# Kernel tuning notes

Hardware: AMD Instinct MI355X
Metric: run time of the kernel (lower is better)

## Reference

```python
import math
import jax, jax.numpy as jnp
from jax import lax

D_MODEL = 1024
BATCH = 2
SEQ = 8192
DEPTH = 2

N_EVEN = (DEPTH + 1) // 2
N_ODD = DEPTH // 2

SSD_HEADS = 16
SSD_HEAD_DIM = 64
SSD_INNER = SSD_HEADS * SSD_HEAD_DIM
SSD_GROUPS = 2
SSD_STATE = 128
SSD_CHUNK = 128
SSD_CONV_DIM = SSD_INNER + 2 * SSD_GROUPS * SSD_STATE
CONV_WIDTH = 4
LRU_HEADS = 16
LRU_WIDTH = D_MODEL
LRU_BLOCK = LRU_WIDTH // LRU_HEADS
LRU_C = 8.0
IN_SPLITS = (SSD_INNER,
             SSD_INNER + SSD_CONV_DIM,
             SSD_INNER + SSD_CONV_DIM + SSD_HEADS,
             SSD_INNER + SSD_CONV_DIM + SSD_HEADS + LRU_WIDTH)
IN_COLS = IN_SPLITS[-1] + LRU_WIDTH
MIX_WIDTH = SSD_INNER + LRU_WIDTH
DIFF_HEADS = 8
DIFF_HEAD_DIM = 64
ROPE_DIM = DIFF_HEAD_DIM // 4
ROPE_THETA = 500000.0
Q_BLOCK = 128
D_FF = 4 * D_MODEL
ALPHA = (2 * DEPTH) ** 0.25
BETA = (8 * DEPTH) ** -0.25
EPS = 1e-5


def layer_norm(x, g, b):
    xf = x.astype(jnp.float32)
    mu = jnp.mean(xf, axis=-1, keepdims=True)
    var = jnp.mean(jnp.square(xf - mu), axis=-1, keepdims=True)
    return ((xf - mu) * lax.rsqrt(var + EPS)).astype(x.dtype) * g + b


def rms_normalize(x):
    xf = x.astype(jnp.float32)
    return (xf * lax.rsqrt(jnp.mean(jnp.square(xf), axis=-1, keepdims=True) + EPS)).astype(x.dtype)


def causal_conv(x, w, b):
    y = lax.conv_general_dilated(x, w[:, None, :], window_strides=(1,),
                                 padding=[(CONV_WIDTH - 1, 0)],
                                 dimension_numbers=('NWC', 'WIO', 'NWC'),
                                 feature_group_count=x.shape[-1])
    return y + b


def ssd_chunked(x, dt, a, bmat, cmat):
    bsz, s, h, p = x.shape
    g, n = bmat.shape[-2], bmat.shape[-1]
    r = h // g
    nc, l = s // SSD_CHUNK, SSD_CHUNK
    xdt = (x * dt[..., None]).reshape(bsz, nc, l, g, r, p)
    adt = (dt * a).reshape(bsz, nc, l, g, r).transpose(0, 3, 4, 1, 2)
    bc = bmat.reshape(bsz, nc, l, g, n)
    cc = cmat.reshape(bsz, nc, l, g, n)
    a_cum = jnp.cumsum(adt, axis=-1)
    causal = jnp.tril(jnp.ones((l, l), dtype=bool))
    seg = a_cum[..., :, None] - a_cum[..., None, :]
    decay = jnp.exp(jnp.where(causal, seg, -jnp.inf))
    cb = jnp.einsum('bclgn,bcsgn->bgcls', cc, bc)
    y_diag = jnp.einsum('bgcls,bgrcls,bcsgrp->bclgrp', cb, decay, xdt)
    decay_states = jnp.exp(a_cum[..., -1:] - a_cum)
    states = jnp.einsum('bcsgn,bgrcs,bcsgrp->bcgrpn', bc, decay_states, xdt)
    chunk_decay = jnp.exp(a_cum[..., -1])

    def step(hs, inp):
        st, dec = inp
        return dec[..., None, None] * hs + st, hs

    h0 = jnp.zeros(states.shape[:1] + states.shape[2:], states.dtype)
    _, prev = lax.scan(step, h0, (jnp.moveaxis(states, 1, 0), jnp.moveaxis(chunk_decay, 3, 0)))
    prev = jnp.moveaxis(prev, 0, 1)
    y_off = jnp.einsum('bclgn,bcgrpn,bgrcl->bclgrp', cc, prev, jnp.exp(a_cum))
    return (y_diag + y_off).reshape(bsz, s, h, p)


def rg_lru(x, w_a, b_a, w_x, b_x, lam):
    bsz, s, _ = x.shape
    xb = x.reshape(bsz, s, LRU_HEADS, LRU_BLOCK)
    r = jax.nn.sigmoid(jnp.einsum('bshi,hij->bshj', xb, w_a) + b_a).reshape(bsz, s, LRU_WIDTH)
    i = jax.nn.sigmoid(jnp.einsum('bshi,hij->bshj', xb, w_x) + b_x).reshape(bsz, s, LRU_WIDTH)
    log_a = (-LRU_C * r * jax.nn.softplus(-lam)).astype(jnp.float32)
    a = jnp.exp(log_a)
    mult = jnp.sqrt(jnp.maximum(-jnp.expm1(2.0 * log_a), 0.0))
    u = mult * (i * x).astype(jnp.float32)

    def combine(c1, c2):
        a1, b1 = c1
        a2, b2 = c2
        return a1 * a2, a2 * b1 + b2

    _, hs = lax.associative_scan(combine, (a, u), axis=1)
    return hs.astype(x.dtype)


def ssd_lru_mixer(x, w_in, ssm_conv_w, ssm_conv_b, dt_bias, a_log, d_skip, ssm_norm_w,
                  lru_conv_w, lru_conv_b, lru_w_a, lru_b_a, lru_w_x, lru_b_x, lru_lambda, w_out):
    bsz, s, _ = x.shape
    proj = x @ w_in
    z, xbc, dt_raw, gate_lru, x_lru = jnp.split(proj, IN_SPLITS, axis=-1)
    xbc = jax.nn.silu(causal_conv(xbc, ssm_conv_w, ssm_conv_b))
    xs, bm, cm = jnp.split(xbc, (SSD_INNER, SSD_INNER + SSD_GROUPS * SSD_STATE), axis=-1)
    dt = jax.nn.softplus(dt_raw + dt_bias)
    a = -jnp.exp(a_log)
    xh = xs.reshape(bsz, s, SSD_HEADS, SSD_HEAD_DIM)
    y = ssd_chunked(xh, dt, a, bm.reshape(bsz, s, SSD_GROUPS, SSD_STATE),
                    cm.reshape(bsz, s, SSD_GROUPS, SSD_STATE))
    y = (y + d_skip[:, None] * xh).reshape(bsz, s, SSD_INNER) * jax.nn.silu(z)
    y_a = rms_normalize(y.reshape(bsz, s, SSD_GROUPS, SSD_INNER // SSD_GROUPS)).reshape(bsz, s, SSD_INNER) * ssm_norm_w
    xl = causal_conv(x_lru, lru_conv_w, lru_conv_b)
    y_b = rg_lru(xl, lru_w_a, lru_b_a, lru_w_x, lru_b_x, lru_lambda) * jax.nn.gelu(gate_lru)
    return jnp.concatenate([y_a, y_b], axis=-1) @ w_out


def partial_rope(t, cos, sin):
    half = ROPE_DIM // 2
    t1, t2, rest = t[..., :half], t[..., half:ROPE_DIM], t[..., ROPE_DIM:]
    return jnp.concatenate([t1 * cos - t2 * sin, t2 * cos + t1 * sin, rest], axis=-1)


def diff_attention(x, positions, w_qkv, lq1, lk1, lq2, lk2, subln_w, w_out, lambda_init):
    bsz, s, _ = x.shape
    q, k, v = jnp.split(x @ w_qkv, 3, axis=-1)
    q = q.reshape(bsz, s, DIFF_HEADS, 2, DIFF_HEAD_DIM)
    k = k.reshape(bsz, s, DIFF_HEADS, 2, DIFF_HEAD_DIM)
    v = v.reshape(bsz, s, DIFF_HEADS, 2 * DIFF_HEAD_DIM)
    inv_freq = ROPE_THETA ** (-jnp.arange(0, ROPE_DIM, 2, dtype=jnp.float32) / ROPE_DIM)
    ang = positions.astype(jnp.float32)[..., None] * inv_freq
    cos = jnp.cos(ang)[:, :, None, None, :].astype(x.dtype)
    sin = jnp.sin(ang)[:, :, None, None, :].astype(x.dtype)
    q = partial_rope(q, cos, sin) * (DIFF_HEAD_DIM ** -0.5)
    k = partial_rope(k, cos, sin)
    lam = (jnp.exp(jnp.sum(lq1.astype(jnp.float32) * lk1.astype(jnp.float32)))
           - jnp.exp(jnp.sum(lq2.astype(jnp.float32) * lk2.astype(jnp.float32))) + lambda_init)
    nb = s // Q_BLOCK
    qb = q.reshape(bsz, nb, Q_BLOCK, DIFF_HEADS, 2, DIFF_HEAD_DIM).transpose(1, 0, 2, 3, 4, 5)
    key_pos = jnp.arange(s)

    def attend(args):
        qblk, start = args
        sc = jnp.einsum('bqhcd,bkhcd->bhcqk', qblk, k).astype(jnp.float32)
        qpos = start + jnp.arange(Q_BLOCK)
        sc = jnp.where(key_pos[None, :] <= qpos[:, None], sc, -jnp.inf)
        p = jax.nn.softmax(sc, axis=-1)
        attn = p[:, :, 0] - lam * p[:, :, 1]
        return jnp.einsum('bhqk,bkhe->bqhe', attn.astype(v.dtype), v)

    o = lax.map(attend, (qb, jnp.arange(nb) * Q_BLOCK))
    o = o.transpose(1, 0, 2, 3, 4).reshape(bsz, s, DIFF_HEADS, 2 * DIFF_HEAD_DIM)
    o = rms_normalize(o) * subln_w * (1.0 - lambda_init)
    return o.reshape(bsz, s, DIFF_HEADS * 2 * DIFF_HEAD_DIM) @ w_out


def sq_relu_mlp(x, w1, w2):
    return jnp.square(jax.nn.relu(x @ w1)) @ w2


def setup_inputs(seed: int = 0) -> dict:
    key = jax.random.key(seed)
    ks = jax.random.split(key, 40)

    def nrm(k, shape, scale):
        return jax.random.normal(k, shape, jnp.float32) * scale

    x = jax.random.normal(ks[0], (BATCH, SEQ, D_MODEL), jnp.float32)
    positions = jnp.broadcast_to(jnp.arange(SEQ, dtype=jnp.int32), (BATCH, SEQ))
    dt0 = jnp.exp(jax.random.uniform(ks[4], (N_EVEN, SSD_HEADS), jnp.float32,
                                     math.log(1e-3), math.log(1e-1)))
    lru_p = jax.random.uniform(ks[14], (N_EVEN, LRU_WIDTH), jnp.float32, 0.9, 0.999) ** (1.0 / LRU_C)
    return {
        "x": x,
        "positions": positions,
        "ssm_w_in": nrm(ks[1], (N_EVEN, D_MODEL, IN_COLS), D_MODEL ** -0.5),
        "ssm_conv_w": nrm(ks[2], (N_EVEN, CONV_WIDTH, SSD_CONV_DIM), CONV_WIDTH ** -0.5),
        "ssm_conv_b": nrm(ks[3], (N_EVEN, SSD_CONV_DIM), 0.02),
        "ssm_dt_bias": dt0 + jnp.log(-jnp.expm1(-dt0)),
        "ssm_a_log": jnp.log(jax.random.uniform(ks[5], (N_EVEN, SSD_HEADS), jnp.float32, 1.0, 16.0)),
        "ssm_d": 1.0 + nrm(ks[6], (N_EVEN, SSD_HEADS), 0.02),
        "ssm_norm_w": 1.0 + nrm(ks[7], (N_EVEN, SSD_INNER), 0.02),
        "lru_conv_w": nrm(ks[8], (N_EVEN, CONV_WIDTH, LRU_WIDTH), CONV_WIDTH ** -0.5),
        "lru_conv_b": nrm(ks[9], (N_EVEN, LRU_WIDTH), 0.02),
        "lru_w_a": nrm(ks[10], (N_EVEN, LRU_HEADS, LRU_BLOCK, LRU_BLOCK), LRU_BLOCK ** -0.5),
        "lru_b_a": nrm(ks[11], (N_EVEN, LRU_HEADS, LRU_BLOCK), 0.02),
        "lru_w_x": nrm(ks[12], (N_EVEN, LRU_HEADS, LRU_BLOCK, LRU_BLOCK), LRU_BLOCK ** -0.5),
        "lru_b_x": nrm(ks[13], (N_EVEN, LRU_HEADS, LRU_BLOCK), 0.02),
        "lru_lambda": jnp.log(lru_p) - jnp.log1p(-lru_p),
        "mix_w_out": nrm(ks[15], (N_EVEN, MIX_WIDTH, D_MODEL), BETA * MIX_WIDTH ** -0.5),
        "attn_w_qkv": nrm(ks[16], (N_ODD, D_MODEL, 3 * DIFF_HEADS * 2 * DIFF_HEAD_DIM), D_MODEL ** -0.5),
        "attn_lq1": nrm(ks[17], (N_ODD, DIFF_HEAD_DIM), 0.1),
        "attn_lk1": nrm(ks[18], (N_ODD, DIFF_HEAD_DIM), 0.1),
        "attn_lq2": nrm(ks[19], (N_ODD, DIFF_HEAD_DIM), 0.1),
        "attn_lk2": nrm(ks[20], (N_ODD, DIFF_HEAD_DIM), 0.1),
        "attn_subln_w": 1.0 + nrm(ks[21], (N_ODD, 2 * DIFF_HEAD_DIM), 0.02),
        "attn_w_out": nrm(ks[22], (N_ODD, DIFF_HEADS * 2 * DIFF_HEAD_DIM, D_MODEL),
                          BETA * (DIFF_HEADS * 2 * DIFF_HEAD_DIM) ** -0.5),
        "ln1_g": 1.0 + nrm(ks[23], (DEPTH, D_MODEL), 0.02),
        "ln1_b": nrm(ks[24], (DEPTH, D_MODEL), 0.02),
        "ff_w1": nrm(ks[25], (DEPTH, D_MODEL, D_FF), D_MODEL ** -0.5),
        "ff_w2": nrm(ks[26], (DEPTH, D_FF, D_MODEL), BETA * D_FF ** -0.5),
        "ln2_g": 1.0 + nrm(ks[27], (DEPTH, D_MODEL), 0.02),
        "ln2_b": nrm(ks[28], (DEPTH, D_MODEL), 0.02),
    }


def reference(x, positions, ssm_w_in, ssm_conv_w, ssm_conv_b, ssm_dt_bias, ssm_a_log, ssm_d,
              ssm_norm_w, lru_conv_w, lru_conv_b, lru_w_a, lru_b_a, lru_w_x, lru_b_x, lru_lambda,
              mix_w_out, attn_w_qkv, attn_lq1, attn_lk1, attn_lq2, attn_lk2, attn_subln_w,
              attn_w_out, ln1_g, ln1_b, ff_w1, ff_w2, ln2_g, ln2_b):
    for layer in range(DEPTH):
        i = layer // 2
        if layer % 2 == 0:
            mix = ssd_lru_mixer(x, ssm_w_in[i], ssm_conv_w[i], ssm_conv_b[i], ssm_dt_bias[i],
                                ssm_a_log[i], ssm_d[i], ssm_norm_w[i], lru_conv_w[i], lru_conv_b[i],
# ... rest of the reference not shown
```

## Files before the change

### kernel.hip

```cpp
#include <hip/hip_runtime.h>
#include <hip/hip_cooperative_groups.h>
#include <cstdio>
#include <cstdint>
#include <cmath>
namespace cg = cooperative_groups;
namespace pg8 {
#define PG8_LAS __attribute__((address_space(3)))
typedef unsigned short bf16_t;
typedef short bf16x8 __attribute__((ext_vector_type(8)));
typedef float f32x4 __attribute__((ext_vector_type(4)));
typedef unsigned u32x4 __attribute__((ext_vector_type(4)));
constexpr int BM = 256, BK = 64, HALF = 128, HTB = HALF * BK * 2  , STAGE_BYTES = 8 * HTB, NXCD = 8, WGM = 8;

__host__ __device__ __forceinline__ int lds_byte(int r, int c) { const int st = (r >> 4) * 2 + (c >> 5), rr = r & 15, cc = c & 31, ob = rr * 64 + cc * 2; return st * 1024 + (ob ^ (((ob >> 9) & 1) << 5)); }
__host__ __device__ __forceinline__ void stage_rc(int b, int& R, int& C) { const int st = b / 1024, sb = b % 1024, swz = sb ^ (((sb >> 9) & 1) << 5); R = (st >> 1) * 16 + swz / 64; C = (st & 1) * 32 + (swz % 64) / 2; }
__host__ __device__ __forceinline__ int perm32(int rho) { const int n = rho >> 4, i = rho & 15; return 8 * (i >> 2) + 4 * n + (i & 3); }

struct Unit { int pm, pn; };
struct Gemm { const bf16_t* A; const bf16_t* Bt; int M, N, K; };

struct StaticOrder {
    int nM, nN, nwg, G, c;
    __host__ __device__ void init(int M, int N, int G_, int c_) { nM = M / BM; nN = N / BM; nwg = nM * nN; G = G_; c = c_; }
    __host__ __device__ bool next(int i, Unit& u) const {
// ... 117 lines not shown
    PG8_BAR;
    if constexpr (Epi::AFTER_DRAIN) { E.fused(acc, cur, wr, wc, fr, fq, lds, wid, lane); S.done(cur); }
#undef PG8_SA
#undef PG8_SB
#undef PG8_STAGE
#undef PG8_LDA
#undef PG8_LDB
#undef PG8_MMA
#undef PG8_WAIT_V
#undef PG8_WAIT_L
#undef PG8_BAR
#undef PG8_SCHED
}
}

typedef unsigned short u16;
typedef short bf16x8 __attribute__((ext_vector_type(8)));
typedef short bf16x4 __attribute__((ext_vector_type(4)));
typedef float f32x4 __attribute__((ext_vector_type(4)));
typedef float f32x2 __attribute__((ext_vector_type(2)));
typedef float f32x16 __attribute__((ext_vector_type(16)));
typedef unsigned u32x4 __attribute__((ext_vector_type(4)));
typedef unsigned u32x2 __attribute__((ext_vector_type(2)));

constexpr int SEQ = 8192, NB = 2, T = NB * SEQ, D = 1024, FF = 4096;
constexpr int NIN = 4864;
constexpr int IN_COLS = 4624;
constexpr float ALPHA = 1.41421356237f, LN_EPS = 1e-5f;
constexpr float LAMBDA_INIT = 0.35550906759f;
constexpr float QSCALE = 0.125f * 1.4426950408889634f;
constexpr size_t MiB = 1u << 20;
constexpr size_t WS_WIN = 0;
constexpr size_t WS_WOUT = WS_WIN + (size_t)NIN * D * 2;
constexpr size_t WS_W1 = WS_WOUT + (size_t)D * 2048 * 2;
constexpr size_t WS_W2 = WS_W1 + 2 * (size_t)FF * D * 2;
constexpr size_t WS_WQKV = WS_W2 + 2 * (size_t)FF * D * 2;
constexpr size_t WS_WAO = WS_WQKV + (size_t)3072 * D * 2;
constexpr size_t WS_WEND = WS_WAO + (size_t)D * D * 2;
static_assert(WS_WEND <= 54 * MiB, "weights");
constexpr size_t WS_DT = 54 * MiB;
constexpr size_t WS_ROPE = 55 * MiB;
constexpr size_t WS_CDEC = 56 * MiB;
constexpr size_t WS_LCA = 56 * MiB + 65536;
constexpr size_t WS_LCH = WS_LCA + 524288;
constexpr size_t WS_ZG = 58 * MiB;
constexpr size_t WS_XBC = 122 * MiB;
constexpr size_t WS_XL = 170 * MiB;
constexpr size_t WS_XB = 202 * MiB;
constexpr size_t WS_END = 234 * MiB;
constexpr size_t WS_H = 58 * MiB;
constexpr size_t WS_QK = 58 * MiB;
constexpr size_t WS_VT = 122 * MiB;
constexpr size_t WS_O = 154 * MiB;
constexpr int LDS_BYTES = 147456;

struct Params { const float* in[30]; float* out; unsigned char* ws; };

__device__ __forceinline__ unsigned f2bf(float f) { unsigned u = __builtin_bit_cast(unsigned, f); return (u + 0x7fffu + ((u >> 16) & 1u)) >> 16; }
__device__ __forceinline__ unsigned pk2(float lo, float hi) { return f2bf(lo) | (f2bf(hi) << 16); }
__device__ __forceinline__ float bf2f(unsigned v) { return __builtin_bit_cast(float, v << 16); }
__device__ __forceinline__ float bflo(unsigned w) { return __builtin_bit_cast(float, w << 16); }
__device__ __forceinline__ float bfhi(unsigned w) { return __builtin_bit_cast(float, w & 0xffff0000u); }
__device__ __forceinline__ int crow(int r, int hi) { return (r & 3) + 8 * (r >> 2) + 4 * hi; }
__device__ __forceinline__ f32x16 mfma32(bf16x8 a, bf16x8 b, f32x16 c) { return __builtin_amdgcn_mfma_f32_32x32x16_bf16(a, b, c, 0, 0, 0); }
__device__ __forceinline__ float softplusf(float x) { return x > 20.f ? x : log1pf(expf(x)); }
__device__ __forceinline__ float sigmoidf(float x) { return 1.f / (1.f + expf(-x)); }
__device__ __forceinline__ float fexp(float x) { return __builtin_amdgcn_exp2f(x * 1.4426950408889634f); }
__device__ __forceinline__ int opaque_tid() { int t = threadIdx.x; asm volatile("" : "+v"(t)); return t; }
__device__ __forceinline__ f32x16 zero16() { f32x16 z; for (int i = 0; i < 16; ++i) z[i] = 0.f; return z; }

template <int MODE> struct Epi {
    static constexpr bool PERM = true, AFTER_DRAIN = false;
    u16* o0; u16* o1; u16* o2; float* f0; const float* base; int ldc;
    __device__ __forceinline__ void operator()(const pg8::f32x4 (&acc)[2][2][4][2], const pg8::Unit& u, int wr, int wc, int fr, int fq) const {
#pragma unroll
        for (int ai = 0; ai < 2; ++ai)
#pragma unroll
            for (int m = 0; m < 4; ++m) {
                const int row = u.pm * 256 + ai * 128 + wr * 64 + m * 16 + fr;
#pragma unroll
                for (int bj = 0; bj < 2; ++bj) {
                    const int col0 = u.pn * 256 + bj * 128 + wc * 32 + 8 * fq;
                    f32x4 v0 = acc[ai][bj][m][0], v1 = acc[ai][bj][m][1];
                    if (MODE == 0) {
                        u16* dst;
                        if (u.pn < 8) dst = o0 + (size_t)row * 2048 + col0;
                        else if (u.pn < 14) dst = o1 + (size_t)row * 1536 + (col0 - 2048);
                        else if (u.pn < 18) dst = o2 + (size_t)row * 1024 + (col0 - 3584);
                        else { if (col0 < 4624) { float* d = f0 + (size_t)row * 16 + (col0 - 4608); *(f32x4*)d = v0; *(f32x4*)(d + 4) = v1; } continue; }
                        u32x4 w; w.x = pk2(v0[0], v0[1]); w.y = pk2(v0[2], v0[3]); w.z = pk2(v1[0], v1[1]); w.w = pk2(v1[2], v1[3]);
                        *(u32x4*)dst = w;
                    } else if (MODE == 1) {
                        const float* bs = base + (size_t)row * 1024 + col0; float* o = f0 + (size_t)row * 1024 + col0;
                        const f32x4 b0 = *(const f32x4*)bs, b1 = *(const f32x4*)(bs + 4);
                        *(f32x4*)o = b0 * ALPHA + v0; *(f32x4*)(o + 4) = b1 * ALPHA + v1;
                    } else if (MODE == 2) {
#pragma unroll
                        for (int i = 0; i < 4; ++i) { float a = fmaxf(v0[i], 0.f), b = fmaxf(v1[i], 0.f); v0[i] = a * a; v1[i] = b * b; }
                        u32x4 w; w.x = pk2(v0[0], v0[1]); w.y = pk2(v0[2], v0[3]); w.z = pk2(v1[0], v1[1]); w.w = pk2(v1[2], v1[3]);
                        *(u32x4*)(o0 + (size_t)row * ldc + col0) = w;
                    } else if (MODE == 3) {
                        if ((wc & 1) == 0) {
                            f32x4 p0, p1;
#pragma unroll
                            for (int i = 0; i < 4; ++i) { p0[i] = __shfl_xor(v0[i], 16); p1[i] = __shfl_xor(v1[i], 16); }
                            if (fq < 2) {
                                const float* rp = base + (size_t)row * 16;
// ... 142 lines not shown
    } else {
#pragma unroll
        for (int j = 0; j < ROWS; ++j) { u32x4 wv; wv.x = pk2(out[j][0], out[j][1]); wv.y = pk2(out[j][2], out[j][3]); wv.z = pk2(out[j][4], out[j][5]); wv.w = pk2(out[j][6], out[j][7]);
            *(u32x4*)(dst + (size_t)(rg * ROWS + j) * RS + ch * 16) = wv; }
    }
}

constexpr int R272 = 272;
__device__ __forceinline__ void ssd_dt_acum(const Params& P, float* s_dt, float* s_ac, int tok0, int g, int tid) {
    const float* dtraw = (const float*)(P.ws + WS_DT);
#pragma unroll
    for (int i = 0; i < 2; ++i) { const int idx = tid + 512 * i, hh = idx >> 7, l = idx & 127, hd = g * 8 + hh;
        s_dt[idx] = softplusf(dtraw[(size_t)(tok0 + l) * 16 + hd] + P.in[5][hd]); }
    __syncthreads();
#pragma unroll
    for (int i = 0; i < 2; ++i) { const int idx = tid + 512 * i, hh = idx >> 7, l = idx & 127, hd = g * 8 + hh;
        const float a = -expf(P.in[6][hd]); float s = 0.f;
        for (int q = 0; q <= l; ++q) s += s_dt[hh * 128 + q] * a;
        s_ac[idx] = s; }
    __syncthreads();
}

__device__ __forceinline__ void ssd_A_unit(const Params& P, unsigned char* lds, int b, int c, int g) {
    const int tid = opaque_tid(), lane = tid & 63, r32 = lane & 31, hi = lane >> 5, w = tid >> 6;
    unsigned char* BT = lds; unsigned char* XsT = lds + 34816;
    float* s_dt = (float*)(lds + 52224); float* s_ac = (float*)(lds + 56320); float* s_rs = (float*)(lds + 60416);
    const int tok0 = b * SEQ + c * 128;
    const u16* XBC = (const u16*)(P.ws + WS_XBC);
    ssd_dt_acum(P, s_dt, s_ac, tok0, g, tid);
    conv_tile<16, 4, true, true>(XBC, 1536, 1024 + g * 128, P.in[3], P.in[4], 1536, (size_t)b * SEQ, c * 128, BT, R272, nullptr, tid);
    for (int hh = 0; hh < 8; ++hh) {
        const int hd = g * 8 + hh;
        __syncthreads();
        if (tid < 128) s_rs[tid] = s_dt[hh * 128 + tid] * expf(s_ac[hh * 128 + 127] - s_ac[hh * 128 + tid]);
        __syncthreads();
        conv_tile<8, 2, true, true>(XBC, 1536, hd * 64, P.in[3], P.in[4], 1536, (size_t)b * SEQ, c * 128, XsT, R272, s_rs, tid);
        __syncthreads();
        const int mi = w >> 2, ni = w & 3;
        f32x16 acc = zero16();
#pragma unroll
        for (int k0 = 0; k0 < 8; ++k0) {
            const bf16x8 a = *(const bf16x8*)(XsT + (32 * mi + r32) * R272 + (16 * k0 + 8 * hi) * 2);
            const bf16x8 bb = *(const bf16x8*)(BT + (32 * ni + r32) * R272 + (16 * k0 + 8 * hi) * 2);
            acc = mfma32(a, bb, acc);
        }
        float* sp = P.out + ((size_t)(b * 64 + c) * 16 + hd) * 8192;
#pragma unroll
        for (int r = 0; r < 16; ++r) sp[(32 * mi + crow(r, hi)) * 128 + 32 * ni + r32] = acc[r];
        if (tid == 0) ((float*)(P.ws + WS_CDEC))[(b * 64 + c) * 16 + hd] = expf(s_ac[hh * 128 + 127]);
    }
    __syncthreads();
}

__device__ __forceinline__ void ssd_C_unit(const Params& P, unsigned char* lds, int b, int c, int g) {
    const int tid = opaque_tid(), lane = tid & 63, r32 = lane & 31, hi = lane >> 5, w = tid >> 6;
    unsigned char* Cs = lds; unsigned char* Ms = lds + 34816; unsigned char* Ps = lds + 69632; unsigned char* Xt = lds + 87040;
    float* s_dt = (float*)(lds + 104448); float* s_ac = (float*)(lds + 108544); float* s_ssq = (float*)(lds + 112640);
    const int tok0 = b * SEQ + c * 128;
    const u16* XBC = (const u16*)(P.ws + WS_XBC); u16* ZG = (u16*)(P.ws + WS_ZG);
    if (tid < 128) s_ssq[tid] = 0.f;
    ssd_dt_acum(P, s_dt, s_ac, tok0, g, tid);
    conv_tile<16, 4, true, false>(XBC, 1536, 1280 + g * 128, P.in[3], P.in[4], 1536, (size_t)b * SEQ, c * 128, Cs, R272, nullptr, tid);
    conv_tile<16, 4, true, false>(XBC, 1536, 1024 + g * 128, P.in[3], P.in[4], 1536, (size_t)b * SEQ, c * 128, Ms, R272, nullptr, tid);
    __syncthreads();
    const int mi = w >> 1, nib = (w & 1) * 2;
    f32x16 cb[2];
#pragma unroll
    for (int t2 = 0; t2 < 2; ++t2) { const int ni = nib + t2; cb[t2] = zero16();
        if (ni <= mi) {
#pragma unroll
            for (int k0 = 0; k0 < 8; ++k0) {
                const bf16x8 a = *(const bf16x8*)(Cs + (32 * mi + r32) * R272 + (16 * k0 + 8 * hi) * 2);
                const bf16x8 bb = *(const bf16x8*)(Ms + (32 * ni + r32) * R272 + (16 * k0 + 8 * hi) * 2);
                cb[t2] = mfma32(a, bb, cb[t2]);
            } } }
    __syncthreads();
    unsigned cbp[2][8];
#pragma unroll
    for (int t2 = 0; t2 < 2; ++t2)
#pragma unroll
        for (int r = 0; r < 8; ++r) cbp[t2][r] = pk2(cb[t2][2 * r], cb[t2][2 * r + 1]);
    const int pt = w & 1;
#pragma unroll 1
    for (int hh = 0; hh < 8; ++hh) {
        const int hd = g * 8 + hh;
#pragma unroll
        for (int t2 = 0; t2 < 2; ++t2) { const int ni = nib + t2; const int s = 32 * ni + r32; const float acs = s_ac[hh * 128 + s], dts = s_dt[hh * 128 + s];
#pragma unroll
            for (int r = 0; r < 16; ++r) { const int l = 32 * mi + crow(r, hi);
                const float cbv = (r & 1) ? bfhi(cbp[t2][r >> 1]) : bflo(cbp[t2][r >> 1]);
                float v = 0.f; if (s <= l) v = cbv * fexp(s_ac[hh * 128 + l] - acs) * dts;
                *(u16*)(Ms + l * R272 + s * 2) = (u16)f2bf(v); } }
        conv_tile<8, 2, true, true>(XBC, 1536, hd * 64, P.in[3], P.in[4], 1536, (size_t)b * SEQ, c * 128, Xt, R272, nullptr, tid);
        { const float* sp = P.out + ((size_t)(b * 64 + c) * 16 + hd) * 8192;
#pragma unroll
            for (int i = 0; i < 4; ++i) { const int idx4 = tid + 512 * i, p = idx4 >> 5, n4 = (idx4 & 31) * 4; const f32x4 v = *(const f32x4*)(sp + p * 128 + n4);
                u32x2 wv; wv.x = pk2(v.x, v.y); wv.y = pk2(v.z, v.w); *(u32x2*)(Ps + p * R272 + n4 * 2) = wv; } }
        __syncthreads();
        f32x16 acc = zero16();
#pragma unroll
        for (int k0 = 0; k0 < 8; ++k0) {
            const bf16x8 a = *(const bf16x8*)(Cs + (32 * mi + r32) * R272 + (16 * k0 + 8 * hi) * 2);
            const bf16x8 bb = *(const bf16x8*)(Ps + (32 * pt + r32) * R272 + (16 * k0 + 8 * hi) * 2);
            acc = mfma32(a, bb, acc);
        }
#pragma unroll
        for (int r = 0; r < 16; ++r) acc[r] *= fexp(s_ac[hh * 128 + 32 * mi + crow(r, hi)]);
#pragma unroll
        for (int k0 = 0; k0 < 8; ++k0) {
            if (16 * k0 <= 32 * mi + 31) {
                const bf16x8 a = *(const bf16x8*)(Ms + (32 * mi + r32) * R272 + (16 * k0 + 8 * hi) * 2);
                const bf16x8 bb = *(const bf16x8*)(Xt + (32 * pt + r32) * R272 + (16 * k0 + 8 * hi) * 2);
                acc = mfma32(a, bb, acc);
            } }
        const float dsk = P.in[7][hd]; const int p = 32 * pt + r32;
#pragma unroll
        for (int r = 0; r < 16; ++r) { const int l = 32 * mi + crow(r, hi);
            const float xv = bf2f(*(const u16*)(Xt + p * R272 + l * 2));
            const float y = acc[r] + dsk * xv;
            u16* zp = ZG + (size_t)(tok0 + l) * 2048 + hd * 64 + p;
            const float z = bf2f(*zp);
            const unsigned ygb = f2bf(y * z / (1.f + fexp(-z)));
            *zp = (u16)ygb;
            const float ygf = bf2f(ygb);
            float sq = ygf * ygf;
            sq += __shfl_xor(sq, 1); sq += __shfl_xor(sq, 2); sq += __shfl_xor(sq, 4); sq += __shfl_xor(sq, 8); sq += __shfl_xor(sq, 16);
            if (r32 == 0) atomicAdd(&s_ssq[l], sq); }
        __syncthreads();
    }
    float rs[16];
#pragma unroll
    for (int r = 0; r < 16; ++r) rs[r] = 1.f / sqrtf(s_ssq[32 * mi + crow(r, hi)] * (1.f / 512.f) + LN_EPS);
#pragma unroll 1
    for (int hh = 0; hh < 8; ++hh) { const int hd = g * 8 + hh, p = 32 * pt + r32; const float nw = P.in[8][hd * 64 + p];
#pragma unroll
        for (int r = 0; r < 16; ++r) { const int l = 32 * mi + crow(r, hi); u16* zp = ZG + (size_t)(tok0 + l) * 2048 + hd * 64 + p;
            const float yv = bf2f(*(volatile u16*)zp);
            *zp = (u16)f2bf(yv * rs[r] * nw); } }
    __syncthreads();
}

template <bool PHASE_C>
__device__ __forceinline__ void lru_unit(const Params& P, unsigned char* lds, int b, int c, int h) {
    const int tid = opaque_tid(), lane = tid & 63, r32 = lane & 31, hi = lane >> 5, w = tid >> 6;
    unsigned char* Xs = lds; unsigned char* WaT = lds + 18432; unsigned char* WxT = lds + 27648;
    float* af = (float*)(lds + 36864); float* uf = (float*)(lds + 69632); float* segA = (float*)(lds + 102400); float* segH = (float*)(lds + 104448);
    const int tok0 = b * SEQ + c * 128;
    const u16* XL = (const u16*)(P.ws + WS_XL); u16* ZG = (u16*)(P.ws + WS_ZG);
    conv_tile<8, 2, false, false>(XL, 1024, h * 64, P.in[9], P.in[10], 1024, (size_t)b * SEQ, c * 128, Xs, 144, nullptr, tid);
    { const int i = tid >> 3, j0 = (tid & 7) * 8;
        const float* wa = P.in[11] + (size_t)h * 4096 + i * 64 + j0; const float* wx = P.in[13] + (size_t)h * 4096 + i * 64 + j0;
#pragma unroll
        for (int e4 = 0; e4 < 2; ++e4) { const f32x4 va = *(const f32x4*)(wa + 4 * e4), vx = *(const f32x4*)(wx + 4 * e4);
#pragma unroll
            for (int e = 0; e < 4; ++e) { *(u16*)(WaT + (j0 + 4 * e4 + e) * 144 + i * 2) = (u16)f2bf(va[e]); *(u16*)(WxT + (j0 + 4 * e4 + e) * 144 + i * 2) = (u16)f2bf(vx[e]); } } }
    __syncthreads();
    {
        const int mi = w >> 1, ni = w & 1;
        f32x16 accA = zero16(), accX = zero16();
#pragma unroll
        for (int k0 = 0; k0 < 4; ++k0) {
            const bf16x8 a = *(const bf16x8*)(Xs + (32 * mi + r32) * 144 + (16 * k0 + 8 * hi) * 2);
            const bf16x8 ba = *(const bf16x8*)(WaT + (32 * ni + r32) * 144 + (16 * k0 + 8 * hi) * 2);
            const bf16x8 bx = *(const bf16x8*)(WxT + (32 * ni + r32) * 144 + (16 * k0 + 8 * hi) * 2);
            accA = mfma32(a, ba, accA); accX = mfma32(a, bx, accX);
        }
        const int j = 32 * ni + r32, chn = h * 64 + j;
        const float ba_ = P.in[12][chn], bx_ = P.in[14][chn], sp = softplusf(-P.in[15][chn]);
#pragma unroll
        for (int r = 0; r < 16; ++r) { const int l = 32 * mi + crow(r, hi);
            const float rg = sigmoidf(accA[r] + ba_), ig = sigmoidf(accX[r] + bx_);
            const float la = -8.0f * rg * sp; const float a = expf(la); const float mult = sqrtf(fmaxf(-expm1f(2.f * la), 0.f));
            const float xl = bf2f(*(const u16*)(Xs + l * 144 + j * 2));
            af[l * 64 + j] = a; uf[l * 64 + j] = mult * (ig * xl); }
    }
    __syncthreads();
    const int j = tid & 63, seg = tid >> 6, chn = h * 64 + j;
    float Pp = 1.f, hl = 0.f;
#pragma unroll
    for (int i = 0; i < 16; ++i) { const int l = seg * 16 + i; const float a = af[l * 64 + j]; hl = a * hl + uf[l * 64 + j]; Pp *= a;
        if (PHASE_C) { uf[l * 64 + j] = hl; af[l * 64 + j] = Pp; } }
    segA[seg * 64 + j] = Pp; segH[seg * 64 + j] = hl;
    __syncthreads();
    float cin = PHASE_C ? ((const float*)(P.ws + WS_LCH))[(size_t)(b * 64 + c) * 1024 + chn] : 0.f;
    float At = 1.f;
    for (int s = 0; s < seg; ++s) { const float a = segA[s * 64 + j]; cin = a * cin + segH[s * 64 + j]; At *= a; }
    if (!PHASE_C) {
        if (seg == 7) { ((float*)(P.ws + WS_LCA))[(size_t)(b * 64 + c) * 1024 + chn] = At * Pp; ((float*)(P.ws + WS_LCH))[(size_t)(b * 64 + c) * 1024 + chn] = Pp * cin + hl; }
    } else {
#pragma unroll
        for (int i = 0; i < 16; ++i) { const int l = seg * 16 + i; const float hv = uf[l * 64 + j] + af[l * 64 + j] * cin;
            u16* gp = ZG + (size_t)(tok0 + l) * 2048 + 1024 + chn; const float gt = bf2f(*gp);
            const float u_ = 0.7978845608028654f * (gt + 0.044715f * gt * gt * gt); const float th = 1.f - 2.f / (1.f + expf(2.f * u_));
            *gp = (u16)f2bf(hv * 0.5f * gt * (1.f + th)); }
    }
    __syncthreads();
}

__device__ __forceinline__ void scan_phase(const Params& P) {
    const int gtid = blockIdx.x * 512 + opaque_tid(), NT_ = gridDim.x * 512;
    float* st = P.out; const float* cdec = (const float*)(P.ws + WS_CDEC);
    for (int e2 = gtid; e2 < 2 * 16 * 4096; e2 += NT_) {
        const int bh = e2 >> 12, b = bh >> 4, h = bh & 15, off = (e2 & 4095) * 2;
        f32x2 prev = (f32x2){0.f, 0.f};
        for (int c0 = 0; c0 < 64; c0 += 8) {
            f32x2 tmp[8]; float dec[8];
#pragma unroll
            for (int q = 0; q < 8; ++q) { tmp[q] = *(const f32x2*)(st + ((size_t)(b * 64 + c0 + q) * 16 + h) * 8192 + off); dec[q] = cdec[(b * 64 + c0 + q) * 16 + h]; }
#pragma unroll
            for (int q = 0; q < 8; ++q) { *(f32x2*)(st + ((size_t)(b * 64 + c0 + q) * 16 + h) * 8192 + off) = prev; prev = prev * dec[q] + tmp[q]; }
        }
    }
    if (gtid < 2048) {
        const int b = gtid >> 10, chn = gtid & 1023; float hin = 0.f;
        const float* cA = (const float*)(P.ws + WS_LCA); float* cH = (float*)(P.ws + WS_LCH);
        for (int c0 = 0; c0 < 64; c0 += 8) {
            float A_[8], H_[8];
#pragma unroll
            for (int q = 0; q < 8; ++q) { A_[q] = cA[(size_t)(b * 64 + c0 + q) * 1024 + chn]; H_[q] = cH[(size_t)(b * 64 + c0 + q) * 1024 + chn]; }
#pragma unroll
            for (int q = 0; q < 8; ++q) { cH[(size_t)(b * 64 + c0 + q) * 1024 + chn] = hin; hin = A_[q] * hin + H_[q]; }
        }
    }
}

namespace att {
constexpr int KROW = 272, VROW = 136, KBYTES = 64 * KROW, VBYTES = 128 * VROW, BUF = KBYTES + VBYTES;
__device__ __forceinline__ void attn_unit(unsigned char* lds, const u16* QK, const u16* Vt, u16* O, const float* subln, float lam, int b, int h, int qb) {
    const int tid = opaque_tid(), lane = tid & 63, r32 = lane & 31, hi = lane >> 5, w = tid >> 6, qg = w >> 1, c = w & 1;
    const int q0 = qb * 128, qw = q0 + 32 * qg;
    const size_t rowbase = (size_t)b * SEQ;
    bf16x8 qf[4];
    { const u16* qp = QK + (rowbase + qw + r32) * 2048 + h * 128 + c * 64 + 8 * hi;
#pragma unroll
      for (int d0 = 0; d0 < 4; ++d0) qf[d0] = *(const bf16x8*)(qp + d0 * 16); }
    f32x16 o[4];
#pragma unroll
    for (int dt = 0; dt < 4; ++dt) o[dt] = zero16();
    float mrun = -1e30f, lrun = 0.f;
    const int NT = 2 * (qb + 1);
    const int krow = tid >> 4, kch = tid & 15, vrow = tid >> 3, vch = tid & 7;
    const u16* kg = QK + (rowbase + krow) * 2048 + 1024 + h * 128 + kch * 8;
    const u16* vg = Vt + (size_t)(h * 128 + vrow) * T + rowbase + vch * 8;
    u32x4 kr[2], vr[2];
#define ATT_LOAD(t) do { kr[0] = *(const u32x4*)(kg + (size_t)(t) * 64 * 2048); kr[1] = *(const u32x4*)(kg + (size_t)(t) * 64 * 2048 + 32 * 2048); \
// ... 47 lines not shown
#pragma unroll
                for (int s = 0; s < 4; ++s) {
                    const unsigned char* ap = vb + (32 * dt + r32) * VROW + (16 * s + 4 * hi) * 2;
                    const u32x2 lo = *(const u32x2*)ap, hi2 = *(const u32x2*)(ap + 16);
                    const bf16x8 vf = __builtin_bit_cast(bf16x8, (u32x4){lo.x, lo.y, hi2.x, hi2.y});
                    o[dt] = mfma32(vf, pb[s], o[dt]);
                }
        }
        if (t + 1 < NT) ATT_STORE(lds + ((t + 1) & 1) * BUF);
        __syncthreads();
    }
#undef ATT_LOAD
#undef ATT_STORE
    const float lt = lrun + __shfl_xor(lrun, 32);
    float* xb = (float*)lds + qg * 4096;
    if (c == 1) { const float inv = lam / lt;
#pragma unroll
        for (int dt = 0; dt < 4; ++dt)
#pragma unroll
            for (int r = 0; r < 16; ++r) xb[(32 * dt + crow(r, hi)) * 32 + r32] = o[dt][r] * inv; }
    __syncthreads();
    if (c == 0) {
        const float inv = 1.f / lt; float ssq = 0.f;
#pragma unroll
        for (int dt = 0; dt < 4; ++dt)
#pragma unroll
            for (int r = 0; r < 16; ++r) { const float v = o[dt][r] * inv - xb[(32 * dt + crow(r, hi)) * 32 + r32]; o[dt][r] = v; ssq += v * v; }
        ssq += __shfl_xor(ssq, 32);
        const float rstd = (1.f - LAMBDA_INIT) / sqrtf(ssq * (1.f / 128.f) + LN_EPS);
        u16* op = O + (rowbase + qw + r32) * 1024 + h * 128;
#pragma unroll
        for (int dt = 0; dt < 4; ++dt)
#pragma unroll
            for (int g4 = 0; g4 < 4; ++g4) { const int d = 32 * dt + 8 * g4 + 4 * hi; const f32x4 sw = *(const f32x4*)(subln + d);
                u32x2 wv; wv.x = pk2(o[dt][4 * g4 + 0] * rstd * sw.x, o[dt][4 * g4 + 1] * rstd * sw.y); wv.y = pk2(o[dt][4 * g4 + 2] * rstd * sw.z, o[dt][4 * g4 + 3] * rstd * sw.w);
                *(u32x2*)(op + d) = wv; }
    }
    __syncthreads();
}
}

__device__ __forceinline__ void attn_phase(const Params& P, unsigned char* lds) {
    float s1 = 0.f, s2 = 0.f;
    for (int i = 0; i < 64; ++i) { s1 += P.in[18][i] * P.in[19][i]; s2 += P.in[20][i] * P.in[21][i]; }
    const float lam = expf(s1) - expf(s2) + LAMBDA_INIT;
    const u16* QK = (const u16*)(P.ws + WS_QK); const u16* Vt = (const u16*)(P.ws + WS_VT); u16* O = (u16*)(P.ws + WS_O);
    for (int p = blockIdx.x; p < 512; p += gridDim.x) {
        const int bh = p >> 5, s = p & 31, b = bh >> 3, h = bh & 7;
        att::attn_unit(lds, QK, Vt, O, P.in[22], lam, b, h, 63 - s);
        att::attn_unit(lds, QK, Vt, O, P.in[22], lam, b, h, s);
    }
}

__global__ void __launch_bounds__(512) hybrid_fwd(Params P) {
    extern __shared__ __attribute__((aligned(16))) unsigned char lds[];
    cg::grid_group grid = cg::this_grid();
    unsigned char* ws = P.ws;
    const int G = gridDim.x, bx = blockIdx.x;
    u16* XB = (u16*)(ws + WS_XB); u16* ZG = (u16*)(ws + WS_ZG); u16* HB = (u16*)(ws + WS_H);

#ifndef PHM
#define PHM 0xffff
#endif
#define PH(n) if (PHM & (1 << (n)))
    PH(0) prologue(P, lds);
    grid.sync();
    PH(1) { Epi<0> E{ZG, (u16*)(ws + WS_XBC), (u16*)(ws + WS_XL), (float*)(ws + WS_DT), nullptr, 0};
      run_gemm<0>(lds, XB, (const u16*)(ws + WS_WIN), T, NIN, D, E); }
    grid.sync();
    PH(2) for (int u = bx; u < 256; u += G) ssd_A_unit(P, lds, u >> 7, (u >> 1) & 63, u & 1);
    PH(3) for (int u = bx; u < 2048; u += G) lru_unit<false>(P, lds, u >> 10, (u >> 4) & 63, u & 15);
    grid.sync();
    PH(4) scan_phase(P);
    grid.sync();
    PH(5) for (int u = bx; u < 256; u += G) ssd_C_unit(P, lds, u >> 7, (u >> 1) & 63, u & 1);
    PH(6) for (int u = bx; u < 2048; u += G) lru_unit<true>(P, lds, u >> 10, (u >> 4) & 63, u & 15);
    grid.sync();
    PH(7) { Epi<1> E{nullptr, nullptr, nullptr, P.out, P.in[0], 0};
      run_gemm<1>(lds, ZG, (const u16*)(ws + WS_WOUT), T, D, 2048, E); }
    grid.sync();
    PH(8) ln_phase(P.out, P.in[24], P.in[25], P.out, XB);
    grid.sync();
    PH(9) { Epi<2> E{HB, nullptr, nullptr, nullptr, nullptr, FF};
      run_gemm<2>(lds, XB, (const u16*)(ws + WS_W1), T, FF, D, E); }
    grid.sync();
    { Epi<1> E{nullptr, nullptr, nullptr, P.out, P.out, 0};
      run_gemm<1>(lds, HB, (const u16*)(ws + WS_W2), T, D, FF, E); }
    grid.sync();
    ln_phase(P.out, P.in[28], P.in[29], P.out, XB);
    grid.sync();
    PH(10) { Epi<3> E{(u16*)(ws + WS_QK), nullptr, nullptr, nullptr, (const float*)(ws + WS_ROPE), 0};
      run_gemm<3>(lds, XB, (const u16*)(ws + WS_WQKV), T, 2048, D, E); }
    PH(11) { Epi<4> E{(u16*)(ws + WS_VT), nullptr, nullptr, nullptr, nullptr, T};
      run_gemm<4>(lds, (const u16*)(ws + WS_WQKV) + (size_t)2048 * D, XB, D, T, D, E); }
    grid.sync();
    PH(12) attn_phase(P, lds);
    grid.sync();
    { Epi<1> E{nullptr, nullptr, nullptr, P.out, P.out, 0};
      run_gemm<1>(lds, (const u16*)(ws + WS_O), (const u16*)(ws + WS_WAO), T, D, D, E); }
    grid.sync();
    ln_phase(P.out, P.in[24] + D, P.in[25] + D, P.out, XB);
    grid.sync();
    { Epi<2> E{HB, nullptr, nullptr, nullptr, nullptr, FF};
      run_gemm<2>(lds, XB, (const u16*)(ws + WS_W1) + (size_t)FF * D, T, FF, D, E); }
    grid.sync();
    { Epi<1> E{nullptr, nullptr, nullptr, P.out, P.out, 0};
      run_gemm<1>(lds, HB, (const u16*)(ws + WS_W2) + (size_t)FF * D, T, D, FF, E); }
    grid.sync();
    ln_phase(P.out, P.in[28] + D, P.in[29] + D, P.out, nullptr);
}

extern "C" void kernel_launch(void* const* d_in, const int* in_sizes, int n_in, void* d_out, int out_size, void* d_ws, size_t ws_size, hipStream_t stream) {
    static int grid = 0;
    if (grid == 0) {
        if (n_in != 30 || in_sizes[0] != T * D || out_size != T * D || ws_size < WS_END) { fprintf(stderr, "kernel_launch: unexpected shapes (n_in %d in0 %d out %d ws %zu)\n", n_in, n_in > 0 ? in_sizes[0] : -1, out_size, ws_size); grid = -1; return; }
        int dev = 0, cus = 0, per_cu = 0;
        hipGetDevice(&dev); hipDeviceGetAttribute(&cus, hipDeviceAttributeMultiprocessorCount, dev);
        hipFuncSetAttribute((const void*)hybrid_fwd, hipFuncAttributeMaxDynamicSharedMemorySize, LDS_BYTES);
        hipOccupancyMaxActiveBlocksPerMultiprocessor(&per_cu, (const void*)hybrid_fwd, 512, LDS_BYTES);
        if (per_cu < 1) { fprintf(stderr, "kernel_launch: occupancy query says %d blocks per CU\n", per_cu); per_cu = 1; }
        (void)hipGetLastError();
        grid = cus;
    }
    if (grid < 0) return;
    Params p{};
    for (int i = 0; i < 30; ++i) p.in[i] = (const float*)d_in[i];
    p.out = (float*)d_out; p.ws = (unsigned char*)d_ws;
    void* args[] = {&p};
    hipError_t e = hipLaunchCooperativeKernel((const void*)hybrid_fwd, dim3(grid), dim3(512), args, LDS_BYTES, stream);
    if (e != hipSuccess) fprintf(stderr, "cooperative launch failed: %s (grid %d)\n", hipGetErrorString(e), grid);
}
```

Measured before the change: 2.597 ms.

## Replace cooperative grid syncs with a hierarchical per-XCD atomic barrier

Every grid.sync after the prologue is replaced by a custom two-level barrier. Blocks first count arrivals per XCD, then the last arriver on each XCD increments a top-level counter, and waiters spin on generation words in workspace. The goal is to cut the latency of the roughly 17 grid-wide syncs in the persistent kernel by reducing cross-XCD atomic traffic. In exchange it adds a host memset of the barrier words before each launch, spin timeouts, and probe macros, and it risks ordering and correctness bugs if the memory fences are insufficient.

```diff
diff --git a/kernel.hip b/kernel.hip
--- a/kernel.hip
+++ b/kernel.hip
@@ -193,7 +193,9 @@
 constexpr size_t WS_QK = 58 * MiB;
 constexpr size_t WS_VT = 122 * MiB;
 constexpr size_t WS_O = 154 * MiB;
-constexpr int LDS_BYTES = 147456;
+constexpr size_t WS_BAR = 57 * MiB + 524288;
+static_assert(WS_LCH + 524288 <= WS_BAR && WS_BAR + 16384 <= WS_ZG, "misc map");
+constexpr int LDS_BYTES = 147456, MISC_OFF = 131072;
 
 struct Params { const float* in[30]; float* out; unsigned char* ws; };
 
@@ -442,7 +444,7 @@
     __syncthreads();
 }
 
-__device__ __forceinline__ void ssd_C_unit(const Params& P, unsigned char* lds, int b, int c, int g) {
+__device__ __forceinline__ void ssd_C_unit(const Params& P, unsigned char* lds, int b, int c, int g, u16* Y, int ldy) {
     const int tid = opaque_tid(), lane = tid & 63, r32 = lane & 31, hi = lane >> 5, w = tid >> 6;
     unsigned char* Cs = lds; unsigned char* Ms = lds + 34816; unsigned char* Ps = lds + 69632; unsigned char* Xt = lds + 87040;
     float* s_dt = (float*)(lds + 104448); float* s_ac = (float*)(lds + 108544); float* s_ssq = (float*)(lds + 112640);
@@ -508,8 +510,8 @@
         for (int r = 0; r < 16; ++r) { const int l = 32 * mi + crow(r, hi);
             const float xv = bf2f(*(const u16*)(Xt + p * R272 + l * 2));
             const float y = acc[r] + dsk * xv;
-            u16* zp = ZG + (size_t)(tok0 + l) * 2048 + hd * 64 + p;
-            const float z = bf2f(*zp);
+            u16* zp = Y + (size_t)(tok0 + l) * ldy + hd * 64 + p;
+            const float z = bf2f(ZG[(size_t)(tok0 + l) * 2048 + hd * 64 + p]);
             const unsigned ygb = f2bf(y * z / (1.f + fexp(-z)));
             *zp = (u16)ygb;
             const float ygf = bf2f(ygb);
@@ -524,14 +526,14 @@
 #pragma unroll 1
     for (int hh = 0; hh < 8; ++hh) { const int hd = g * 8 + hh, p = 32 * pt + r32; const float nw = P.in[8][hd * 64 + p];
 #pragma unroll
-        for (int r = 0; r < 16; ++r) { const int l = 32 * mi + crow(r, hi); u16* zp = ZG + (size_t)(tok0 + l) * 2048 + hd * 64 + p;
+        for (int r = 0; r < 16; ++r) { const int l = 32 * mi + crow(r, hi); u16* zp = Y + (size_t)(tok0 + l) * ldy + hd * 64 + p;
             const float yv = bf2f(*(volatile u16*)zp);
             *zp = (u16)f2bf(yv * rs[r] * nw); } }
     __syncthreads();
 }
 
 template <bool PHASE_C>
-__device__ __forceinline__ void lru_unit(const Params& P, unsigned char* lds, int b, int c, int h) {
+__device__ __forceinline__ void lru_unit(const Params& P, unsigned char* lds, int b, int c, int h, u16* Y, int ldy) {
     const int tid = opaque_tid(), lane = tid & 63, r32 = lane & 31, hi = lane >> 5, w = tid >> 6;
     unsigned char* Xs = lds; unsigned char* WaT = lds + 18432; unsigned char* WxT = lds + 27648;
     float* af = (float*)(lds + 36864); float* uf = (float*)(lds + 69632); float* segA = (float*)(lds + 102400); float* segH = (float*)(lds + 104448);
@@ -580,7 +582,7 @@
     } else {
 #pragma unroll
         for (int i = 0; i < 16; ++i) { const int l = seg * 16 + i; const float hv = uf[l * 64 + j] + af[l * 64 + j] * cin;
-            u16* gp = ZG + (size_t)(tok0 + l) * 2048 + 1024 + chn; const float gt = bf2f(*gp);
+            u16* gp = Y + (size_t)(tok0 + l) * ldy + chn; const float gt = bf2f(ZG[(size_t)(tok0 + l) * 2048 + 1024 + chn]);
             const float u_ = 0.7978845608028654f * (gt + 0.044715f * gt * gt * gt); const float th = 1.f - 2.f / (1.f + expf(2.f * u_));
             *gp = (u16)f2bf(hv * 0.5f * gt * (1.f + th)); }
     }
@@ -734,6 +736,75 @@
     }
 }
 
+#define LAS __attribute__((address_space(3)))
+#define XB_TMO      128
+#define XB_XCNT(j)  (256  + 64 * (j))
+#define XB_XSUB(j)  (1280 + 64 * (j))
+#define XB_XGEN(j)  (2304 + 64 * (j))
+#define XB_TOP      3328
+#define XB_TOPGEN   3392
+#define XCD_BAR_WORDS 3456
+#define XB_SPIN_CAP (1u << 18)
+
+__device__ __forceinline__ unsigned xb_ld(unsigned* p)              { return __hip_atomic_load(p, __ATOMIC_RELAXED, __HIP_MEMORY_SCOPE_AGENT); }
+__device__ __forceinline__ unsigned xb_add(unsigned* p, unsigned v) { return __hip_atomic_fetch_add(p, v, __ATOMIC_RELAXED, __HIP_MEMORY_SCOPE_AGENT); }
+__device__ __forceinline__ unsigned xb_xcc_id() { return (unsigned)__builtin_amdgcn_s_getreg((3 << 11) | 20) & 0xFu; }
+#define XB_SPIN(cond, bar) do { unsigned _sp = 0; while (cond) { __builtin_amdgcn_s_sleep(1); \
+    if ((++_sp & 255u) == 0u) { if (xb_ld(&(bar)[XB_TMO])) break; if (_sp > XB_SPIN_CAP) { atomicAdd(&(bar)[XB_TMO], 1u); break; } } } } while (0)
+
+struct XcdBarrier {
+    unsigned* bar; unsigned x;
+    volatile LAS unsigned* st;
+};
+
+__device__ __forceinline__ XcdBarrier xcd_barrier_post(unsigned* bar, volatile LAS unsigned* st) {
+    XcdBarrier b; b.bar = bar; b.x = xb_xcc_id(); b.st = st;
+    if (threadIdx.x == 0) (void)xb_add(&bar[XB_XCNT(b.x)], 1u);
+    return b;
+}
+__device__ __forceinline__ void xcd_barrier_complete(unsigned* bar, unsigned x, unsigned& nloc, unsigned& nx) {
+    const unsigned G = gridDim.x * gridDim.y * gridDim.z;
+    unsigned sum, cnt, mine, sp = 0u;
+    for (;;) {
+        sum = 0u; cnt = 0u; mine = 0u;
+#pragma unroll
+        for (unsigned j = 0; j < 16; ++j) { const unsigned c = xb_ld(&bar[XB_XCNT(j)]); sum += c; cnt += (c > 0u) ? 1u : 0u; mine = (j == x) ? c : mine; }
+        if (sum == G) break;
+        __builtin_amdgcn_s_sleep(1);
+        if ((++sp & 255u) == 0u) { if (xb_ld(&bar[XB_TMO])) break; if (sp > XB_SPIN_CAP) { atomicAdd(&bar[XB_TMO], 1u); break; } }
+    }
+    nloc = mine > 0u ? mine : 1u; nx = cnt > 0u ? cnt : 1u;
+}
+
+__device__ __forceinline__ void xcd_barrier(const XcdBarrier& b) {
+    asm volatile("s_waitcnt vmcnt(0)" ::: "memory");
+    __syncthreads();
+    if (threadIdx.x == 0) {
+        unsigned* bar = b.bar;
+        __builtin_amdgcn_s_waitcnt(0);
+        unsigned nloc = b.st[0], nx = b.st[1];
+        if (nloc == 0u) { xcd_barrier_complete(bar, b.x, nloc, nx); b.st[0] = nloc; b.st[1] = nx; }
+        const unsigned old = xb_add(&bar[XB_XSUB(b.x)], 1u);
+        const unsigned gen = old / nloc;
+        if (old + 1u == (gen + 1u) * nloc) {
+            __builtin_amdgcn_fence(__ATOMIC_RELEASE, "agent");
+            asm volatile("s_waitcnt vmcnt(0)" ::: "memory");
+            const unsigned og = xb_add(&bar[XB_TOP], 1u);
+            const unsigned tg = og / nx;
+            if (og + 1u == (tg + 1u) * nx) xb_add(&bar[XB_TOPGEN], 1u);
+            else XB_SPIN(xb_ld(&bar[XB_TOPGEN]) == tg, bar);
+            __builtin_amdgcn_fence(__ATOMIC_ACQUIRE, "agent");
+            xb_add(&bar[XB_XGEN(b.x)], 1u);
+            asm volatile("s_waitcnt vmcnt(0)" ::: "memory");
+        } else {
+            XB_SPIN(xb_ld(&bar[XB_XGEN(b.x)]) == gen, bar);
+            __builtin_amdgcn_fence(__ATOMIC_ACQUIRE, "agent");
+            asm volatile("s_waitcnt vmcnt(0)" ::: "memory");
+        }
+    }
+    __syncthreads();
+}
+
 __global__ void __launch_bounds__(512) hybrid_fwd(Params P) {
     extern __shared__ __attribute__((aligned(16))) unsigned char lds[];
     cg::grid_group grid = cg::this_grid();
@@ -744,51 +815,72 @@
 #ifndef PHM
 #define PHM 0xffff
 #endif
-#define PH(n) if (PHM & (1 << (n)))
+#ifndef DBLM
+#define DBLM 0
+#endif
+#define PH(n) for (int rep_ = 0; rep_ < (((DBLM) >> (n)) & 1) + 1; ++rep_) if (PHM & (1 << (n)))
+    unsigned* barw = (unsigned*)(ws + WS_BAR);
+    volatile LAS unsigned* MISC = (volatile LAS unsigned*)((LAS unsigned char*)lds + MISC_OFF);
+    if (threadIdx.x < 2) MISC[threadIdx.x] = 0u;
+    __syncthreads();
     PH(0) prologue(P, lds);
     grid.sync();
+    XcdBarrier xbar = xcd_barrier_post(barw, MISC);
+#define GSYNC() xcd_barrier(xbar)
     PH(1) { Epi<0> E{ZG, (u16*)(ws + WS_XBC), (u16*)(ws + WS_XL), (float*)(ws + WS_DT), nullptr, 0};
       run_gemm<0>(lds, XB, (const u16*)(ws + WS_WIN), T, NIN, D, E); }
-    grid.sync();
+    GSYNC();
     PH(2) for (int u = bx; u < 256; u += G) ssd_A_unit(P, lds, u >> 7, (u >> 1) & 63, u & 1);
-    PH(3) for (int u = bx; u < 2048; u += G) lru_unit<false>(P, lds, u >> 10, (u >> 4) & 63, u & 15);
-    grid.sync();
+    PH(3) for (int u = bx; u < 2048; u += G) lru_unit<false>(P, lds, u >> 10, (u >> 4) & 63, u & 15, nullptr, 0);
+    GSYNC();
+#ifdef PROBE_SYNC
+    for (int i_ = 0; i_ < 10; ++i_) GSYNC();
+#endif
+#ifdef PROBE_SCAN
+    if (0)
+#endif
     PH(4) scan_phase(P);
-    grid.sync();
-    PH(5) for (int u = bx; u < 256; u += G) ssd_C_unit(P, lds, u >> 7, (u >> 1) & 63, u & 1);
-    PH(6) for (int u = bx; u < 2048; u += G) lru_unit<true>(P, lds, u >> 10, (u >> 4) & 63, u & 15);
-    grid.sync();
+    GSYNC();
+#ifdef PROBE_SSDC
+    for (int u = bx; u < 256; u += G) ssd_C_unit(P, lds, u >> 7, (u >> 1) & 63, u & 1, XB, 1024);
+#endif
+#ifdef PROBE_LRUC
+    for (int u = bx; u < 2048; u += G) lru_unit<true>(P, lds, u >> 10, (u >> 4) & 63, u & 15, XB, 1024);
+#endif
+    PH(5) for (int u = bx; u < 256; u += G) ssd_C_unit(P, lds, u >> 7, (u >> 1) & 63, u & 1, ZG, 2048);
+    PH(6) for (int u = bx; u < 2048; u += G) lru_unit<true>(P, lds, u >> 10, (u >> 4) & 63, u & 15, ZG + 1024, 2048);
+    GSYNC();
     PH(7) { Epi<1> E{nullptr, nullptr, nullptr, P.out, P.in[0], 0};
       run_gemm<1>(lds, ZG, (const u16*)(ws + WS_WOUT), T, D, 2048, E); }
-    grid.sync();
+    GSYNC();
     PH(8) ln_phase(P.out, P.in[24], P.in[25], P.out, XB);
-    grid.sync();
+    GSYNC();
     PH(9) { Epi<2> E{HB, nullptr, nullptr, nullptr, nullptr, FF};
       run_gemm<2>(lds, XB, (const u16*)(ws + WS_W1), T, FF, D, E); }
-    grid.sync();
+    GSYNC();
     { Epi<1> E{nullptr, nullptr, nullptr, P.out, P.out, 0};
       run_gemm<1>(lds, HB, (const u16*)(ws + WS_W2), T, D, FF, E); }
-    grid.sync();
+    GSYNC();
     ln_phase(P.out, P.in[28], P.in[29], P.out, XB);
-    grid.sync();
+    GSYNC();
     PH(10) { Epi<3> E{(u16*)(ws + WS_QK), nullptr, nullptr, nullptr, (const float*)(ws + WS_ROPE), 0};
       run_gemm<3>(lds, XB, (const u16*)(ws + WS_WQKV), T, 2048, D, E); }
     PH(11) { Epi<4> E{(u16*)(ws + WS_VT), nullptr, nullptr, nullptr, nullptr, T};
       run_gemm<4>(lds, (const u16*)(ws + WS_WQKV) + (size_t)2048 * D, XB, D, T, D, E); }
-    grid.sync();
+    GSYNC();
     PH(12) attn_phase(P, lds);
-    grid.sync();
+    GSYNC();
     { Epi<1> E{nullptr, nullptr, nullptr, P.out, P.out, 0};
       run_gemm<1>(lds, (const u16*)(ws + WS_O), (const u16*)(ws + WS_WAO), T, D, D, E); }
-    grid.sync();
+    GSYNC();
     ln_phase(P.out, P.in[24] + D, P.in[25] + D, P.out, XB);
-    grid.sync();
+    GSYNC();
     { Epi<2> E{HB, nullptr, nullptr, nullptr, nullptr, FF};
       run_gemm<2>(lds, XB, (const u16*)(ws + WS_W1) + (size_t)FF * D, T, FF, D, E); }
-    grid.sync();
+    GSYNC();
     { Epi<1> E{nullptr, nullptr, nullptr, P.out, P.out, 0};
       run_gemm<1>(lds, HB, (const u16*)(ws + WS_W2) + (size_t)FF * D, T, D, FF, E); }
-    grid.sync();
+    GSYNC();
     ln_phase(P.out, P.in[28] + D, P.in[29] + D, P.out, nullptr);
 }
 
@@ -805,6 +897,7 @@
         grid = cus;
     }
     if (grid < 0) return;
+    if (hipMemsetAsync((char*)d_ws + WS_BAR, 0, 16384, stream) != hipSuccess) { fprintf(stderr, "kernel_launch: memset of the barrier words failed\n"); return; }
     Params p{};
     for (int i = 0; i < 30; ++i) p.in[i] = (const float*)d_in[i];
     p.out = (float*)d_out; p.ws = (unsigned char*)d_ws;
```

Measured after the change: 2.254 ms. 13.2% less time.
